# Kernel optimization log

Hardware: AMD Instinct MI355X
Metric: run time of the kernel (lower is better)

The kernel has to match this reference:

```python
import math
import jax, jax.numpy as jnp
from jax import lax
import numpy as np

D_MODEL = 2048
BATCH = 8
SEQ = 2048
DEPTH = 4
DEC_BATCH = 32
DEC_SEQ = 64
PAST_LEN = 1024

CHUNK = 64
D_MIX = D_MODEL
A_HEADS = 4
A_HEAD_DIM = 128
A_WIDTH = A_HEADS * A_HEAD_DIM
IDX_HEADS = 16
IDX_DIM = 64
DSA_TOPK = 256
B_HEADS = 4
B_HEAD_DIM = 128
B_WIDTH = B_HEADS * B_HEAD_DIM
B_PREV_CHUNKS = 8
B_WIN = B_PREV_CHUNKS * CHUNK
REL_CLIP = 128
C_WIDTH = D_MIX - A_WIDTH - B_WIDTH
C_HEAD_DIM = 64
C_HEADS = C_WIDTH // C_HEAD_DIM
C_GROUPS = 4
C_STATE = 128
CONV_W = 4
CONV_DIM = C_WIDTH + 2 * C_GROUPS * C_STATE
D_FF = 4 * D_MODEL
ROPE_THETA = 500000.0
EPS = 1e-5

_COLS = (A_WIDTH, A_WIDTH, A_WIDTH, IDX_HEADS * IDX_DIM, IDX_DIM, IDX_HEADS,
         B_WIDTH, B_WIDTH, B_WIDTH,
         C_WIDTH, CONV_DIM, C_HEADS)
SPLIT_OFFSETS = tuple(int(v) for v in np.cumsum(_COLS)[:-1])
IN_COLS = int(sum(_COLS))


def rms_norm(x, w):
    x32 = x.astype(jnp.float32)
    y = x32 * lax.rsqrt(jnp.mean(x32 * x32, axis=-1, keepdims=True) + EPS)
    return y.astype(x.dtype) * w


def partial_rope(x, pos):
    d = x.shape[-1]
    rot = d // 4
    half = rot // 2
    inv = ROPE_THETA ** (-jnp.arange(half, dtype=jnp.float32) * 2.0 / rot)
    ang = pos.astype(jnp.float32)[:, None] * inv[None, :]
    cos = jnp.cos(ang)[None, :, None, :]
    sin = jnp.sin(ang)[None, :, None, :]
    x32 = x.astype(jnp.float32)
    x1, x2 = x32[..., :half], x32[..., half:rot]
    out = jnp.concatenate([x1 * cos - x2 * sin, x2 * cos + x1 * sin, x32[..., rot:]], axis=-1)
    return out.astype(x.dtype)


def dsa_select_attend(q, qi, wi, k, v, ki, limit, topk):
    S = k.shape[1]
    d = q.shape[-1]
    idx_logits = jnp.einsum('bqhd,bsd->bqhs', qi, ki).astype(jnp.float32) * IDX_DIM ** -0.5
    score = jnp.einsum('bqhs,bqh->bqs', jax.nn.relu(idx_logits), wi.astype(jnp.float32))
    admissible = jnp.arange(S) < limit
    score = jnp.where(admissible[None, None, :], score, -jnp.inf)
    _, sel = lax.top_k(score, topk)
    valid = sel < limit
    kg = jax.vmap(lambda kk, ii: kk[ii])(k, sel)
    vg = jax.vmap(lambda vv, ii: vv[ii])(v, sel)
    logits = jnp.einsum('bqhd,bqkhd->bhqk', q, kg).astype(jnp.float32) * d ** -0.5
    logits = jnp.where(valid[:, None, :, :], logits, -jnp.inf)
    p = jax.nn.softmax(logits, axis=-1).astype(v.dtype)
    return jnp.einsum('bhqk,bqkhd->bqhd', p, vg)


def dsa_prompt(q, qi, wi, k, v, ki):
    b, t = q.shape[:2]
    nc = t // CHUNK
    topk = min(DSA_TOPK, t // 4)

    def one_chunk(c):
        s0 = c * CHUNK
        sl = lambda a: lax.dynamic_slice_in_dim(a, s0, CHUNK, axis=1)
        return dsa_select_attend(sl(q), sl(qi), sl(wi), k, v, ki, s0 + CHUNK, topk)

    o = lax.map(one_chunk, jnp.arange(nc))
    return jnp.moveaxis(o, 0, 1).reshape(b, t, A_HEADS, A_HEAD_DIM)


def dsa_sample(q, qi, wi, k, v, ki):
    L = k.shape[1]
    topk = min(DSA_TOPK, L // 4)

    def one_seq(a):
        return dsa_select_attend(*[z[None] for z in a], L, topk)[0]

    return lax.map(one_seq, (q, qi, wi, k, v, ki))


def rel_bias(table, rel):
    return table[:, jnp.clip(rel, -REL_CLIP, REL_CLIP) + REL_CLIP]


def band_attn_prompt(q, k, v, table):
    b, t, h, d = q.shape
    nc = t // CHUNK
    nb = B_PREV_CHUNKS + 1
    qc = q.reshape(b, nc, CHUNK, h, d)
    pad = ((0, 0), (B_WIN, 0), (0, 0), (0, 0))
    kc = jnp.pad(k, pad).reshape(b, nc + B_PREV_CHUNKS, CHUNK, h, d)
    vc = jnp.pad(v, pad).reshape(b, nc + B_PREV_CHUNKS, CHUNK, h, d)
    band_idx = jnp.arange(nc)[:, None] + jnp.arange(nb)[None, :]
    kb = kc[:, band_idx].reshape(b, nc, nb * CHUNK, h, d)
    vb = vc[:, band_idx].reshape(b, nc, nb * CHUNK, h, d)
    j = jnp.arange(nb * CHUNK)
    rel = (B_WIN + jnp.arange(CHUNK))[:, None] - j[None, :]
    valid = (jnp.arange(nc)[:, None] * CHUNK - B_WIN + j[None, :]) >= 0
    logits = jnp.einsum('bcqhd,bckhd->bchqk', qc, kb).astype(jnp.float32) * d ** -0.5
    logits = logits + rel_bias(table, rel).astype(jnp.float32)[None, None]
    logits = jnp.where(valid[None, :, None, None, :], logits, -jnp.inf)
    p = jax.nn.softmax(logits, axis=-1).astype(v.dtype)
    o = jnp.einsum('bchqk,bckhd->bcqhd', p, vb)
    return o.reshape(b, t, h, d)


def band_attn_sample(q, k_new, v_new, k_buf, v_buf, table):
    t = q.shape[1]
    d = q.shape[-1]
    nbuf = k_buf.shape[1]
    k = jnp.concatenate([k_buf, k_new], axis=1)
    v = jnp.concatenate([v_buf, v_new], axis=1)
    rel = (nbuf + jnp.arange(t))[:, None] - jnp.arange(nbuf + t)[None, :]
    logits = jnp.einsum('bqhd,bkhd->bhqk', q, k).astype(jnp.float32) * d ** -0.5
    logits = logits + rel_bias(table, rel).astype(jnp.float32)[None]
    p = jax.nn.softmax(logits, axis=-1).astype(v.dtype)
    return jnp.einsum('bhqk,bkhd->bqhd', p, v)


def causal_dwconv(x, buf, w, bias):
    t = x.shape[1]
    xp = jnp.concatenate([buf, x], axis=1)
    y = bias + xp[:, 0:t] * w[0]
    for j in range(1, CONV_W):
        y = y + xp[:, j:j + t] * w[j]
    return y, xp[:, -(CONV_W - 1):]


def segsum(a):
    T = a.shape[-1]
    cs = jnp.cumsum(a, axis=-1)
    seg = cs[..., :, None] - cs[..., None, :]
    mask = jnp.tril(jnp.ones((T, T), dtype=bool))
    return jnp.where(mask, seg, -jnp.inf)


def ssd_scan(x, dt, a, bm, cm, h0, block):
    b, L, H, P = x.shape
    nc = L // block
    xd = (x * dt[..., None]).reshape(b, nc, block, H, P)
    ad = (dt * a).reshape(b, nc, block, H).transpose(0, 3, 1, 2)
    bm = bm.reshape(b, nc, block, H, -1)
    cm = cm.reshape(b, nc, block, H, -1)
    a_cs = jnp.cumsum(ad, axis=-1)
    decay_in = jnp.exp(segsum(ad))
    cb = jnp.einsum('bclhn,bcshn->bhcls', cm, bm)
    y_diag = jnp.einsum('bhcls,bcshp->bclhp', cb * decay_in, xd)
    decay_to_end = jnp.exp(a_cs[..., -1:] - a_cs)
    chunk_states = jnp.einsum('bclhn,bhcl,bclhp->bchpn', bm, decay_to_end, xd)
    states = jnp.concatenate([h0[:, None], chunk_states], axis=1)
    chunk_decay = jnp.exp(segsum(jnp.pad(a_cs[..., -1], ((0, 0), (0, 0), (1, 0)))))
    states = jnp.einsum('bhzc,bchpn->bzhpn', chunk_decay, states)
    h_in, h_last = states[:, :-1], states[:, -1]
    y_off = jnp.einsum('bclhn,bchpn,bhcl->bclhp', cm, h_in, jnp.exp(a_cs))
    return (y_diag + y_off).reshape(b, L, H, P), h_last


def ssd_mixer(z, xbc, dt_raw, conv_buf, h0, conv_w, conv_b, dt_bias, a_log, d_skip, gate_norm, block):
    f32 = jnp.float32
    b, t = z.shape[:2]
    xbc_c, new_buf = causal_dwconv(xbc, conv_buf, conv_w, conv_b)
    xbc_c = jax.nn.silu(xbc_c)
    xs, bs, cs = jnp.split(xbc_c, [C_WIDTH, C_WIDTH + C_GROUPS * C_STATE], axis=-1)
    rep = C_HEADS // C_GROUPS
    xs = xs.reshape(b, t, C_HEADS, C_HEAD_DIM).astype(f32)
    bs = jnp.repeat(bs.reshape(b, t, C_GROUPS, C_STATE).astype(f32), rep, axis=2)
    cs = jnp.repeat(cs.reshape(b, t, C_GROUPS, C_STATE).astype(f32), rep, axis=2)
    dt = jax.nn.softplus(dt_raw.astype(f32) + dt_bias.astype(f32))
    a = -jnp.exp(a_log.astype(f32))
    y, h_last = ssd_scan(xs, dt, a, bs, cs, h0.astype(f32), block)
    y = (y + d_skip.astype(f32)[:, None] * xs).reshape(b, t, C_WIDTH)
    g = (y * jax.nn.silu(z.astype(f32))).reshape(b, t, C_GROUPS, C_WIDTH // C_GROUPS)
    g = g * lax.rsqrt(jnp.mean(g * g, axis=-1, keepdims=True) + EPS)
    out = g.reshape(b, t, C_WIDTH).astype(z.dtype) * gate_norm
    return out, h_last.astype(z.dtype), new_buf


def trunk_layer(x, pos, lw, past):
    (norm1, w_in, w_out, b_rel, conv_w, conv_b, dt_bias, a_log, d_skip, gate_norm,
     norm2, w_up, w_down) = lw
    b, t, _ = x.shape
    h = rms_norm(x, norm1)
    proj = jnp.einsum('btd,de->bte', h, w_in)
    aq, ak, av, iq, ik, iw, bq, bk, bv, cz, cxbc, cdt = jnp.split(proj, SPLIT_OFFSETS, axis=-1)
    aq = partial_rope(aq.reshape(b, t, A_HEADS, A_HEAD_DIM), pos)
    ak = partial_rope(ak.reshape(b, t, A_HEADS, A_HEAD_DIM), pos)
    av = av.reshape(b, t, A_HEADS, A_HEAD_DIM)
    iq = partial_rope(iq.reshape(b, t, IDX_HEADS, IDX_DIM), pos)
    ik = partial_rope(ik.reshape(b, t, 1, IDX_DIM), pos)[:, :, 0]
    iw = iw * IDX_HEADS ** -0.5
    bq = bq.reshape(b, t, B_HEADS, B_HEAD_DIM)
    bk = bk.reshape(b, t, B_HEADS, B_HEAD_DIM)
    bv = bv.reshape(b, t, B_HEADS, B_HEAD_DIM)
    if past is None:
        o_a = dsa_prompt(aq, iq, iw, ak, av, ik)
        o_b = band_attn_prompt(bq, bk, bv, b_rel)
        conv_buf = jnp.zeros((b, CONV_W - 1, CONV_DIM), x.dtype)
        h0 = jnp.zeros((b, C_HEADS, C_HEAD_DIM, C_STATE), jnp.float32)
        block = CHUNK
        nkeep = min(B_WIN, t)
        b_k_rows, b_v_rows = bk[:, t - nkeep:], bv[:, t - nkeep:]
    else:
        pk, pv, pki, pbk, pbv, ph, pconv = past
        o_a = dsa_sample(aq, iq, iw,
                         jnp.concatenate([pk, ak], axis=1),
                         jnp.concatenate([pv, av], axis=1),
                         jnp.concatenate([pki, ik], axis=1))
        o_b = band_attn_sample(bq, bk, bv, pbk, pbv, b_rel)
        conv_buf, h0, block = pconv, ph, t
        b_k_rows, b_v_rows = bk, bv
    o_c, h_last, conv_new = ssd_mixer(cz, cxbc, cdt, conv_buf, h0, conv_w, conv_b,
                                      dt_bias, a_log, d_skip, gate_norm, block)
    mix = jnp.concatenate([o_a.reshape(b, t, A_WIDTH), o_b.reshape(b, t, B_WIDTH), o_c], axis=-1)
    x = x + jnp.einsum('bte,ed->btd', mix, w_out)
    u = jax.nn.relu(jnp.einsum('btd,df->btf', rms_norm(x, norm2), w_up))
    x = x + jnp.einsum('btf,fd->btd', jnp.square(u), w_down)
    return x, (ak, av, ik, b_k_rows, b_v_rows, h_last, conv_new)


def stack_states(states):
    return [jnp.stack([s[i] for s in states], axis=0) for i in range(7)]


def setup_inputs(seed: int = 0) -> dict:
    key = jax.random.key(seed)
    ks = jax.random.split(key, 24)
    f32 = jnp.float32
# ... rest of the reference not shown
```

## Files before the change

kernel.hip:

```cpp
#include <hip/hip_runtime.h>
#include <cstdio>
#include <cstdint>
#include <cstddef>
namespace pg8 {
#define PG8_LAS __attribute__((address_space(3)))
typedef unsigned short bf16_t;
typedef short bf16x8 __attribute__((ext_vector_type(8)));
typedef float f32x4 __attribute__((ext_vector_type(4)));
typedef unsigned u32x4 __attribute__((ext_vector_type(4)));
constexpr int BM = 256, BK = 64, HALF = 128, HTB = HALF * BK * 2  , STAGE_BYTES = 8 * HTB, NXCD = 8, WGM = 8;

__host__ __device__ __forceinline__ int lds_byte(int r, int c) { const int st = (r >> 4) * 2 + (c >> 5), rr = r & 15, cc = c & 31, ob = rr * 64 + cc * 2; return st * 1024 + (ob ^ (((ob >> 9) & 1) << 5)); }
__host__ __device__ __forceinline__ void stage_rc(int b, int& R, int& C) { const int st = b / 1024, sb = b % 1024, swz = sb ^ (((sb >> 9) & 1) << 5); R = (st >> 1) * 16 + swz / 64; C = (st & 1) * 32 + (swz % 64) / 2; }
__host__ __device__ __forceinline__ int perm32(int rho) { const int n = rho >> 4, i = rho & 15; return 8 * (i >> 2) + 4 * n + (i & 3); }

struct Unit { int pm, pn; };
struct Gemm { const bf16_t* A; const bf16_t* Bt; int M, N, K; };

struct StaticOrder {
    int nM, nN, nwg, G, c;
    __host__ __device__ void init(int M, int N, int G_, int c_) { nM = M / BM; nN = N / BM; nwg = nM * nN; G = G_; c = c_; }
    __host__ __device__ bool next(int i, Unit& u) const {
        const long L = (long)i * G + c; if (L >= nwg) return false;
        int wgid = (int)L; { const int q = nwg / NXCD, r = nwg % NXCD, xcd = wgid % NXCD, off = wgid / NXCD; wgid = (xcd < r ? xcd * (q + 1) : r * (q + 1) + (xcd - r) * q) + off; }
        const int nig = WGM * nN, gid = wgid / nig, fm = gid * WGM, gsz = (nM - fm) < WGM ? (nM - fm) : WGM;
        u.pm = fm + ((wgid % nig) % gsz); u.pn = (wgid % nig) / gsz; return true;
    }
    __device__ __forceinline__ void a_ready(const Unit&) const {}
    __device__ __forceinline__ void done(const Unit&) const {}
};

typedef float f32x2_t __attribute__((ext_vector_type(2)));
typedef __bf16 bf16x2_t __attribute__((ext_vector_type(2)));
__device__ __forceinline__ unsigned cvt_pk_bf16(float lo, float hi) { f32x2_t v = {lo, hi}; bf16x2_t b = __builtin_convertvector(v, bf16x2_t); return __builtin_bit_cast(unsigned, b); }

template <int ACT  > struct EpiBf16 {
    static constexpr bool PERM = true, AFTER_DRAIN = false;
    bf16_t* O; int ldc;
    __device__ __forceinline__ void operator()(const f32x4 (&acc)[2][2][4][2], const Unit& u, int wr, int wc, int fr, int fq) const {
        const int row0 = u.pm * BM + wr * 64 + fr; const int col0 = u.pn * BM + wc * 32 + 8 * fq;
#pragma unroll
        for (int ai = 0; ai < 2; ++ai)
#pragma unroll
            for (int m = 0; m < 4; ++m) { bf16_t* rowp = O + (size_t)(row0 + ai * HALF + m * 16) * ldc + col0;
#pragma unroll
                for (int bj = 0; bj < 2; ++bj) { f32x4 v0 = acc[ai][bj][m][0], v1 = acc[ai][bj][m][1];
                    if (ACT == 1) {
#pragma unroll
                        for (int j = 0; j < 4; ++j) { const float a = v0[j] > 0.f ? v0[j] : 0.f, b = v1[j] > 0.f ? v1[j] : 0.f; v0[j] = a * a; v1[j] = b * b; } }
// ... 2 lines not shown
    }
};
struct EpiResF32 {
    static constexpr bool PERM = false, AFTER_DRAIN = false;
    float* X; int ldc;
    __device__ __forceinline__ void operator()(const f32x4 (&acc)[2][2][4][2], const Unit& u, int wr, int wc, int fr, int fq) const {
        const int row0 = u.pm * BM + wr * 64 + fr, col0 = u.pn * BM + wc * 32 + 4 * fq;
#pragma unroll
        for (int ai = 0; ai < 2; ++ai)
#pragma unroll
            for (int m = 0; m < 4; ++m) { float* rowp = X + (size_t)(row0 + ai * HALF + m * 16) * ldc + col0;
                f32x4 b[2][2];
#pragma unroll
                for (int bj = 0; bj < 2; ++bj)
#pragma unroll
                    for (int n = 0; n < 2; ++n) b[bj][n] = *(const f32x4*)(rowp + bj * HALF + n * 16);
#pragma unroll
                for (int bj = 0; bj < 2; ++bj)
#pragma unroll
                    for (int n = 0; n < 2; ++n) *(f32x4*)(rowp + bj * HALF + n * 16) = b[bj][n] + acc[ai][bj][m][n];
                asm volatile("" ::: "memory"); }
    }
};
template <class Epi, class Sched, bool ALIGN_EPI = false, bool SP2 = false>
__device__ __forceinline__ void gemm_phase(PG8_LAS unsigned char* lds, const Gemm g, const Sched& S, const Epi& E) {
    int tid_ = threadIdx.x; asm volatile("" : "+v"(tid_));
    const int tid = tid_, wid = __builtin_amdgcn_readfirstlane(tid >> 6), lane = tid & 63, wr = wid >> 2, wc = wid & 3, fr = lane & 15, fq = lane >> 4;
    const int K = g.K, nt = K / BK;
    unsigned voffA[2], voffB[2];
#pragma unroll
    for (int i = 0; i < 2; ++i) { int R, C; stage_rc(tid * 16 + i * 8192, R, C); const int Rb = Epi::PERM ? ((R & ~31) + perm32(R & 31)) : R;
        voffA[i] = (unsigned)(R * K + C) * 2u; voffB[i] = (unsigned)(Rb * K + C) * 2u; }
    const size_t kstep = (size_t)(BK * 2);
    const size_t hstep = (size_t)HALF * K * 2;
    const size_t tstep = 2 * hstep;
    const unsigned ldsw = (unsigned)wid * 1024u;
    const int aoff = lds_byte(wr * 64 + fr, fq * 8), boff = lds_byte(wc * 32 + fr, fq * 8);
#define PG8_SA(b, h) (((b) * 2 + (h)) * HTB)
#define PG8_SB(b, h) ((4 + (b) * 2 + (h)) * HTB)
#define PG8_STAGE(bufoff, gbase, voff) do { _Pragma("unroll") for (int _i = 0; _i < 2; ++_i) \
        __builtin_amdgcn_global_load_lds((const unsigned*)((const char*)(gbase) + (voff)[_i]), (PG8_LAS unsigned*)(lds + (bufoff) + ldsw + _i * 8192), 16, 0, 0); } while (0)
#define PG8_LDA(dst, b, h) do { _Pragma("unroll") for (int m = 0; m < 4; ++m) _Pragma("unroll") for (int k = 0; k < 2; ++k) dst[m][k] = *(const PG8_LAS bf16x8*)(lds + PG8_SA(b, h) + aoff + m * 2048 + k * 1024); } while (0)
#define PG8_LDB(dst, b, h) do { _Pragma("unroll") for (int n = 0; n < 2; ++n) _Pragma("unroll") for (int k = 0; k < 2; ++k) dst[n][k] = *(const PG8_LAS bf16x8*)(lds + PG8_SB(b, h) + boff + n * 2048 + k * 1024); } while (0)
#define PG8_MMA(ai, bj, At, Bt) do { __builtin_amdgcn_s_setprio(1); _Pragma("unroll") for (int m = 0; m < 4; ++m) _Pragma("unroll") for (int n = 0; n < 2; ++n) _Pragma("unroll") for (int k = 0; k < 2; ++k) \
        acc[ai][bj][m][n] = __builtin_amdgcn_mfma_f32_16x16x32_bf16(Bt[n][k], At[m][k], acc[ai][bj][m][n], 0, 0, 0); __builtin_amdgcn_s_setprio(0); } while (0)
#define PG8_WAIT_V(n) asm volatile("s_waitcnt vmcnt(" #n ")" ::: "memory")
#define PG8_WAIT_L(n) asm volatile("s_waitcnt lgkmcnt(" #n ")" ::: "memory")
#define PG8_BAR __builtin_amdgcn_s_barrier()
#define PG8_SCHED __builtin_amdgcn_sched_barrier(0)
    Unit cur, nxt; int ui = 0;
    if (!S.next(0, cur)) return;
    f32x4 acc[2][2][4][2];
#pragma unroll
    for (int a = 0; a < 2; ++a)
#pragma unroll
        for (int b = 0; b < 2; ++b)
#pragma unroll
            for (int m = 0; m < 4; ++m)
#pragma unroll
                for (int n = 0; n < 2; ++n) acc[a][b][m][n] = (f32x4){0.f, 0.f, 0.f, 0.f};
    bf16x8 At[4][2], B0[2][2], B1[2][2];
    const char* cA = (const char*)g.A + (size_t)cur.pm * tstep; const char* cB = (const char*)g.Bt + (size_t)cur.pn * tstep;
    S.a_ready(cur);
    if constexpr (SP2) {
        PG8_STAGE(PG8_SB(0, 0), cB, voffB); PG8_STAGE(PG8_SB(0, 1), cB + hstep, voffB); PG8_STAGE(PG8_SA(0, 0), cA, voffA); PG8_STAGE(PG8_SA(0, 1), cA + hstep, voffA);
        if (wr == 1) PG8_BAR;
        PG8_WAIT_V(2); PG8_BAR;
        PG8_STAGE(PG8_SB(1, 0), cB + kstep, voffB); PG8_STAGE(PG8_SA(1, 0), cA + kstep, voffA); PG8_STAGE(PG8_SB(1, 1), cB + hstep + kstep, voffB);
        PG8_WAIT_V(6); PG8_BAR;
    } else {
        PG8_STAGE(PG8_SB(0, 0), cB, voffB); PG8_STAGE(PG8_SA(0, 0), cA, voffA); PG8_STAGE(PG8_SB(0, 1), cB + hstep, voffB); PG8_STAGE(PG8_SA(0, 1), cA + hstep, voffA);
        if (wr == 1) PG8_BAR;
        PG8_WAIT_V(4); PG8_BAR;
        PG8_STAGE(PG8_SB(1, 0), cB + kstep, voffB); PG8_STAGE(PG8_SA(1, 0), cA + kstep, voffA); PG8_STAGE(PG8_SB(1, 1), cB + hstep + kstep, voffB);
        PG8_WAIT_V(6); PG8_BAR;
    }
    for (;;) {
        const bool has_next = S.next(ui + 1, nxt);
        const char* nA = has_next ? (const char*)g.A + (size_t)nxt.pm * tstep : cA; const char* nB = has_next ? (const char*)g.Bt + (size_t)nxt.pn * tstep : cB;
        for (int t = 0; t < nt; t += 2) {
            const bool last = (t == nt - 2);
            const char* a1 = cA + (size_t)(t + 1) * kstep;
            const char* a2 = last ? nA : cA + (size_t)(t + 2) * kstep; const char* b2 = last ? nB : cB + (size_t)(t + 2) * kstep;
            const char* a3 = a2 + kstep; const char* b3 = b2 + kstep;
            if (last && has_next) S.a_ready(nxt);
            if constexpr (SP2) {
            PG8_LDB(B0, 0, 0); PG8_LDB(B1, 0, 1); PG8_SCHED; PG8_LDA(At, 0, 0); PG8_STAGE(PG8_SA(1, 1), a1 + hstep, voffA);
            PG8_WAIT_V(8); PG8_WAIT_L(0); PG8_BAR; PG8_MMA(0, 0, At, B0); PG8_MMA(0, 1, At, B1); PG8_BAR; PG8_SCHED;
            PG8_LDA(At, 0, 1); PG8_STAGE(PG8_SB(0, 0), b2, voffB); PG8_STAGE(PG8_SB(0, 1), b2 + hstep, voffB); PG8_STAGE(PG8_SA(0, 0), a2, voffA);
            PG8_WAIT_V(8); PG8_WAIT_L(0); PG8_BAR; PG8_MMA(1, 0, At, B0); PG8_MMA(1, 1, At, B1); PG8_BAR; PG8_SCHED;
            PG8_LDB(B0, 1, 0); PG8_LDB(B1, 1, 1); PG8_SCHED; PG8_LDA(At, 1, 0); PG8_STAGE(PG8_SA(0, 1), a2 + hstep, voffA);
            PG8_WAIT_V(8); PG8_WAIT_L(0); PG8_BAR; PG8_MMA(0, 0, At, B0); PG8_MMA(0, 1, At, B1); PG8_BAR; PG8_SCHED;
            PG8_LDA(At, 1, 1); PG8_STAGE(PG8_SB(1, 0), b3, voffB); PG8_STAGE(PG8_SB(1, 1), b3 + hstep, voffB); PG8_STAGE(PG8_SA(1, 0), a3, voffA);
            PG8_WAIT_V(8); PG8_WAIT_L(0); PG8_BAR; PG8_MMA(1, 0, At, B0); PG8_MMA(1, 1, At, B1); PG8_BAR; PG8_SCHED;
            } else {
            PG8_LDB(B0, 0, 0); PG8_SCHED; PG8_LDA(At, 0, 0); PG8_STAGE(PG8_SA(1, 1), a1 + hstep, voffA);
            PG8_WAIT_L(8); PG8_BAR; PG8_WAIT_L(0); PG8_MMA(0, 0, At, B0); PG8_BAR; PG8_SCHED;
            PG8_LDB(B1, 0, 1); PG8_STAGE(PG8_SB(0, 0), b2, voffB);
            PG8_BAR; PG8_WAIT_L(0); PG8_MMA(0, 1, At, B1); PG8_BAR;
            PG8_LDA(At, 0, 1); PG8_STAGE(PG8_SA(0, 0), a2, voffA);
            PG8_BAR; PG8_WAIT_L(0); PG8_MMA(1, 0, At, B0); PG8_BAR; PG8_SCHED;
            PG8_STAGE(PG8_SB(0, 1), b2 + hstep, voffB);
// ... 200 lines not shown
DI bf16* w_up_t(const Ctx& C, int l)  { return (bf16*)(C.ws + WS_W + (size_t)l * W_LAYER_B + W_IN_B + W_OUT_B); }
DI bf16* w_dn_t(const Ctx& C, int l)  { return (bf16*)(C.ws + WS_W + (size_t)l * W_LAYER_B + W_IN_B + W_OUT_B + W_UP_B); }

DI int q_next(const Ctx& C, unsigned* head) {
    volatile LAS int* slot = (volatile LAS int*)(C.lds + LDSCTL_OFF + 64);
    __syncthreads();
    if (C.tid == 0) *slot = (int)__hip_atomic_fetch_add(head, 1u, __ATOMIC_RELAXED, __HIP_MEMORY_SCOPE_AGENT);
    __syncthreads();
    return *slot;
}

DI void p0_transpose_item(const float* W, int K, int N, bf16* WT, LAS float* scr, int item, int lane) {
    const int nblk = N / 32, kb = item / nblk, nb = item % nblk, k0 = 64 * kb, n0 = 32 * nb;
#pragma unroll 8
    for (int i = 0; i < 32; ++i) { const int kk = 2 * i + (lane >> 5); scr[kk * 33 + (lane & 31)] = W[(size_t)(k0 + kk) * N + n0 + (lane & 31)]; }
    asm volatile("s_waitcnt lgkmcnt(0)" ::: "memory");
    const int c = lane & 7;
#pragma unroll
    for (int j = 0; j < 4; ++j) { const int n = (lane >> 3) + 8 * j; const LAS float* s = scr + (8 * c) * 33 + n;
        u32x4 o; o.x = pk2(s[0 * 33], s[1 * 33]); o.y = pk2(s[2 * 33], s[3 * 33]); o.z = pk2(s[4 * 33], s[5 * 33]); o.w = pk2(s[6 * 33], s[7 * 33]);
        *(u32x4*)(WT + (size_t)(n0 + n) * K + k0 + 8 * c) = o; }
    asm volatile("s_waitcnt lgkmcnt(0)" ::: "memory");
}
DI void rms_row(const float* src, float* xcopy, const float* w, bf16* outb, float* outf, int lane) {
    f32x4 v[8]; float ss = 0.f;
#pragma unroll
    for (int j = 0; j < 8; ++j) { v[j] = ((const f32x4*)src)[lane + 64 * j]; ss += (v[j].x * v[j].x + v[j].y * v[j].y) + (v[j].z * v[j].z + v[j].w * v[j].w); }
    if (xcopy) {
#pragma unroll
        for (int j = 0; j < 8; ++j) ((f32x4*)xcopy)[lane + 64 * j] = v[j];
    }
    ss = wave_sum(ss);
    const float rs = 1.0f / sqrtf(ss * (1.0f / DM) + EPS);
#pragma unroll
    for (int j = 0; j < 8; ++j) { const f32x4 wv = ((const f32x4*)w)[lane + 64 * j]; const f32x4 o = v[j] * rs * wv;
        if (outb) { u32x2 p; p.x = pk2(o.x, o.y); p.y = pk2(o.z, o.w); ((u32x2*)outb)[lane + 64 * j] = p; }
        if (outf) ((f32x4*)outf)[lane + 64 * j] = o; }
}
DI void sincos_tab(float ang, float& c, float& s) {
    const double a = (double)ang; const double kq = rint(a * 0.63661977236758134308); const double x = a - kq * 1.57079632679489661923; const double x2 = x * x;
    const double sn = x * (1.0 + x2 * (-1.0 / 6 + x2 * (1.0 / 120 + x2 * (-1.0 / 5040 + x2 * (1.0 / 362880 + x2 * (-1.0 / 39916800 + x2 * (1.0 / 6227020800.0)))))));
    const double cn = 1.0 + x2 * (-0.5 + x2 * (1.0 / 24 + x2 * (-1.0 / 720 + x2 * (1.0 / 40320 + x2 * (-1.0 / 3628800 + x2 * (1.0 / 479001600 + x2 * (-1.0 / 87178291200.0)))))));
    const int q = ((int)kq) & 3;
    const double cc = (q == 0) ? cn : (q == 1) ? -sn : (q == 2) ? -cn : sn;
    const double sc = (q == 0) ? sn : (q == 1) ? cn : (q == 2) ? -sn : -cn;
    c = (float)cc; s = (float)sc;
}
DI void p0_prologue(const Ctx& C, const Args& A) {
    LAS float* scr = (LAS float*)(C.lds + C.wave * 16384);
    const int gw = C.bid * NWAVES + C.wave, NGW = C.G * NWAVES;
// ... 184 lines not shown
                const bf16x8 vt = __builtin_shufflevector(lo, hi, 0, 1, 2, 3, 4, 5, 6, 7);
                o[d] = mfma32(vt, pf[s2], o[d]);
            }
        if (tile + 1 < tile_hi) { ATT_VSTORE(cur ^ 1); if (tile + 2 < tile_hi) ATT_VLOAD(tile + 2); }
        __syncthreads();
    }
#undef ATT_KLOAD
#undef ATT_VLOAD
#undef ATT_VSTORE
    const float inv = 1.0f / lsum;
    bf16* orow = Op + (size_t)q * ostride + head * 128 + 4 * hh;
#pragma unroll
    for (int d = 0; d < 4; ++d)
#pragma unroll
        for (int g = 0; g < 4; ++g) { u32x2 p; p.x = pk2(o[d][4 * g] * inv, o[d][4 * g + 1] * inv); p.y = pk2(o[d][4 * g + 2] * inv, o[d][4 * g + 3] * inv);
            *(u32x2*)(orow + 32 * d + 8 * g) = p; }
}

DI unsigned fkey(float f) { const unsigned u = __float_as_uint(f); return (u & 0x80000000u) ? ~u : (u | 0x80000000u); }
template <int NR>
DI void topk_pair(const float* SCq  , LAS unsigned* SELa  , int NT, int r, int hh, int lane) {
    unsigned v[NR];
#pragma unroll
    for (int i = 0; i < NR; ++i) { const float f = (i < NT) ? __hip_atomic_load(SCq + i * 32 + r, __ATOMIC_RELAXED, __HIP_MEMORY_SCOPE_AGENT) : -INFINITY; v[i] = fkey(f); }
    unsigned T = 0u;
#pragma unroll 1
    for (int bit = 31; bit >= 8; --bit) {
        const unsigned cand = T | (1u << bit); unsigned cnt = 0u;
#pragma unroll
        for (int i = 0; i < NR; ++i) asm("v_cmp_ge_u32 vcc, %1, %2\n\tv_addc_co_u32 %0, vcc, 0, %0, vcc" : "+v"(cnt) : "v"(v[i]), "v"(cand) : "vcc");
        unsigned t0 = 0u, t1 = 0u;
#pragma unroll
        for (int b = 0; b < 7; ++b) { const unsigned long long mk = __ballot((cnt >> b) & 1u); t0 += (unsigned)__popc((unsigned)mk) << b; t1 += (unsigned)__popc((unsigned)(mk >> 32)) << b; }
        if ((hh ? t1 : t0) >= 256u) T = cand;
    }
#pragma unroll
    for (int i = 0; i < NR; ++i) { unsigned long long mk = __ballot(v[i] >= T); if (i >= NT) mk = 0ull;
        if (lane == 0) { SELa[i] = (unsigned)mk; SELa[64 + i] = (unsigned)(mk >> 32); } }
}
DI void dsa_unit(const Ctx& C, int l, int u) {
    int lane = C.lane; asm volatile("" : "+v"(lane));
    const int w = C.wave, r = lane & 31, hh = lane >> 5;
    const bf16* PROJ = ws_bf(C, WS_PU);
    int qrow0, NT, limit; KVSrc S; const bf16* ik0; const bf16* ik1; int iks0, ikn0;
    if (u < 256) { const int c = 31 - (u >> 3), b = u & 7; qrow0 = b * SEQ + c * 64; NT = 2 * (c + 1); limit = 64 * (c + 1);
        const bf16* base = PROJ + (size_t)(b * SEQ) * INP;
        S.k0 = base + C_AK; S.v0 = base + C_AV; S.s0 = INP; S.n0 = limit; S.k1 = S.k0; S.v1 = S.v0; S.s1 = INP;
        ik0 = base + C_IK; iks0 = INP; ikn0 = limit; ik1 = ik0;
    } else { const int b = u - 256; qrow0 = NTP + b * DSEQ; NT = (PAST + DSEQ) / 32; limit = PAST + DSEQ;
        const bf16* nb = PROJ + (size_t)qrow0 * INP;
        S.k0 = ws_bf(C, WS_CAK) + (size_t)b * PAST * 512; S.v0 = ws_bf(C, WS_CAV) + (size_t)b * PAST * 512; S.s0 = 512; S.n0 = PAST; S.k1 = nb + C_AK; S.v1 = nb + C_AV; S.s1 = INP;
        ik0 = ws_bf(C, WS_CKI) + (size_t)b * PAST * 64; iks0 = 64; ikn0 = PAST; ik1 = nb + C_IK;
    }
    float* SC = ws_f(C, WS_SC) + (size_t)C.bid * 64 * 2048;
    LAS unsigned* SEL = (LAS unsigned*)(C.lds + ATT_SEL);
    if (limit > 256) {
#pragma unroll 1
    for (int pass = 0; pass < 2; ++pass) {
        bf16x8 af[2][4]; float wt[2][16];
#pragma unroll
        for (int np = 0; np < 2; ++np) { const int pp = pass * 2 + np;
            const bf16* ap = PROJ + (size_t)(qrow0 + 8 * w + 2 * pp + (r >> 4)) * INP + C_IQ + (r & 15) * 64 + 8 * hh;
#pragma unroll
            for (int ks = 0; ks < 4; ++ks) af[np][ks] = *(const bf16x8*)(ap + 16 * ks);
#pragma unroll
            for (int i = 0; i < 16; ++i) { const int qi = 8 * w + 2 * pp + (i >> 3), hd = (i & 3) + 8 * ((i >> 2) & 1) + 4 * hh;
                wt[np][i] = bf2f(PROJ[(size_t)(qrow0 + qi) * INP + C_IW + hd]) * (0.25f * 0.125f); } }
        bf16x8 bk[4], bn[4];
#define IDX_LOAD(dst_, tile_) do { const int key_ = (tile_) * 32 + r; const bf16* kp_ = (key_ < ikn0 ? ik0 + (size_t)key_ * iks0 : ik1 + (size_t)(key_ - ikn0) * INP) + 8 * hh; \
            _Pragma("unroll") for (int ks_ = 0; ks_ < 4; ++ks_) dst_[ks_] = *(const bf16x8*)(kp_ + 16 * ks_); } while (0)
        IDX_LOAD(bn, 0);
#pragma unroll 1
        for (int tile = 0; tile < NT; ++tile) {
#pragma unroll
            for (int ks = 0; ks < 4; ++ks) bk[ks] = bn[ks];
            if (tile + 1 < NT) IDX_LOAD(bn, tile + 1);
#pragma unroll
            for (int np = 0; np < 2; ++np) {
                f32x16 acc;
#pragma unroll
                for (int i = 0; i < 16; ++i) acc[i] = 0.f;
#pragma unroll
                for (int ks = 0; ks < 4; ++ks) acc = mfma32(af[np][ks], bk[ks], acc);
                float p0 = 0.f, p1 = 0.f;
#pragma unroll
                for (int i = 0; i < 8; ++i) { p0 += fmaxf(acc[i], 0.f) * wt[np][i]; p1 += fmaxf(acc[8 + i], 0.f) * wt[np][8 + i]; }
                const float t0 = p0 + __shfl_xor(p0, 32), t1 = p1 + __shfl_xor(p1, 32);
                const int ql = 8 * w + 2 * (pass * 2 + np) + hh;
                SC[(size_t)ql * 2048 + tile * 32 + r] = hh ? t1 : t0;
            }
        }
    }
#undef IDX_LOAD
    asm volatile("s_waitcnt vmcnt(0)" ::: "memory");
#pragma unroll 1
    for (int pp = 0; pp < 4; ++pp) {
        const float* SCq = SC + (size_t)(8 * w + 2 * pp + hh) * 2048; LAS unsigned* SELa = SEL + (8 * w + 2 * pp) * 64;
        if (NT <= 16) topk_pair<16>(SCq, SELa, NT, r, hh, lane);
        else if (NT <= 32) topk_pair<32>(SCq, SELa, NT, r, hh, lane);
        else if (NT <= 48) topk_pair<48>(SCq, SELa, NT, r, hh, lane);
        else topk_pair<64>(SCq, SELa, NT, r, hh, lane);
    }
    } else {
        for (int i = lane; i < 8 * 64; i += 64) SEL[8 * w * 64 + i] = ((i & 63) < NT) ? 0xffffffffu : 0u;
    }
    __syncthreads();
    attn_unit<0>(C, PROJ + (size_t)qrow0 * INP + C_AQ, INP, S, 0, NT, ws_bf(C, WS_MIX) + (size_t)qrow0 * DM, DM);
}

DI void band_unit(const Ctx& C, const Args& A, int l, int u) {
    const bf16* PROJ = ws_bf(C, WS_PU);
    int qrow0, tlo; KVSrc S;
    if (u < 256) { const int c = 31 - (u >> 3), b = u & 7; qrow0 = b * SEQ + c * 64; tlo = c < 8 ? (8 - c) * 2 : 0;
        const bf16* base = PROJ + ((ptrdiff_t)b * SEQ + c * 64 - BWIN) * INP;
        S.k0 = base + C_BK; S.v0 = base + C_BV; S.s0 = INP; S.n0 = BWIN + 64; S.k1 = S.k0; S.v1 = S.v0; S.s1 = INP;
    } else { const int b = u - 256; qrow0 = NTP + b * DSEQ; tlo = 0;
        const bf16* nb = PROJ + (size_t)qrow0 * INP;
        S.k0 = ws_bf(C, WS_CBK) + (size_t)b * BWIN * 512; S.v0 = ws_bf(C, WS_CBV) + (size_t)b * BWIN * 512; S.s0 = 512; S.n0 = BWIN; S.k1 = nb + C_BK; S.v1 = nb + C_BV; S.s1 = INP;
    }
    LAS float* bt = (LAS float*)(C.lds + ATT_SEL);
    const float* brel = A.in[12] + (size_t)l * 4 * 257;
    for (int i = C.tid; i < 4 * 257; i += NTHR) bt[i] = brel[i];
    __syncthreads();
    attn_unit<1>(C, PROJ + (size_t)qrow0 * INP + C_BQ, INP, S, tlo, (BWIN + 64) / 32, ws_bf(C, WS_MIX) + (size_t)qrow0 * DM + 512, DM);
}

DI void ssd_unit(const Ctx& C, const Args& A, int l, int row0, int nchunks, int h, const float* h0, float* hout) {
    int tid = C.tid, lane = C.lane; asm volatile("" : "+v"(tid), "+v"(lane));
    const int w = C.wave, r = lane & 31, hh = lane >> 5, g = h >> 2;
// ... 85 lines not shown
            for (int k = 0; k < 8; ++k) { const float yy = y[k] + dsk * xraw[k]; y[k] = yy * z[k] / (1.f + __expf(-z[k])); }
            float* gp = G + (size_t)(rbase + erow) * 1024 + h * 64 + ech * 8;
            ((f32x4*)gp)[0] = (f32x4){y[0], y[1], y[2], y[3]}; ((f32x4*)gp)[1] = (f32x4){y[4], y[5], y[6], y[7]};
        }
    }
#undef SSD_LOAD
    if (w >= 4) { const int nb = w - 4;
#pragma unroll
        for (int pb = 0; pb < 2; ++pb)
#pragma unroll
            for (int i = 0; i < 16; ++i) hout[(32 * pb + crow(i, hh)) * 128 + 32 * nb + r] = Hacc[pb][i]; }
}

DI void gate_norm_phase(const Ctx& C, const Args& A, int l) {
    const int gw = C.bid * NWAVES + C.wave, NGW = C.G * NWAVES; const float* gn = A.in[18] + (size_t)l * 1024;
    for (int m = gw; m < NTOK; m += NGW) { const float* grow = ws_f(C, WS_G) + (size_t)m * 1024; bf16* orow = ws_bf(C, WS_MIX) + (size_t)m * DM + 1024;
#pragma unroll
        for (int g = 0; g < 4; ++g) { const f32x4 v = ((const f32x4*)grow)[g * 64 + C.lane]; const float ss = wave_sum((v.x * v.x + v.y * v.y) + (v.z * v.z + v.w * v.w));
            const float rs = 1.0f / sqrtf(ss * (1.0f / 256.f) + EPS); const f32x4 wv = ((const f32x4*)gn)[g * 64 + C.lane]; const f32x4 o = v * rs * wv;
            u32x2 p; p.x = pk2(o.x, o.y); p.y = pk2(o.z, o.w); ((u32x2*)orow)[g * 64 + C.lane] = p; } }
}
DI void norm_phase(const Ctx& C, const float* w, bf16* outb, float* outf) {
    const int gw = C.bid * NWAVES + C.wave, NGW = C.G * NWAVES;
    for (int m = gw; m < NTOK; m += NGW) rms_row(ws_f(C, WS_X) + (size_t)m * DM, nullptr, w, outb ? outb + (size_t)m * DM : nullptr, outf ? outf + (size_t)m * DM : nullptr, C.lane);
}

#ifndef MK_ONE_LAUNCH
#define MK_ONE_LAUNCH 1
#endif
#ifndef PHASE_MASK
#define PHASE_MASK 0xFFFF
#endif
#define EN(k) (((PHASE_MASK) >> (k)) & 1)
constexpr int PH_PER_LAYER = 9, NPHASE = 1 + DEPTH * PH_PER_LAYER;
__global__ void __launch_bounds__(NTHR, 2) fwd(Args args) {
    extern __shared__ __attribute__((aligned(16))) unsigned char lds_raw[];
    Ctx C;
    C.lds = (LAS unsigned char*)lds_raw;
    C.tid = threadIdx.x; C.lane = C.tid & 63; C.wave = __builtin_amdgcn_readfirstlane(C.tid >> 6); C.G = gridDim.x; C.bid = blockIdx.x;
    C.ws = args.ws; C.out = args.out; C.ctl = (unsigned*)(args.ws + WS_CTL);
    const Args& A = args;
    for (int u = C.tid; u < (LDS_BYTES - LDSCTL_OFF) / 4; u += NTHR) ((LAS unsigned*)(C.lds + LDSCTL_OFF))[u] = 0u;
    __syncthreads();
    const int lo = args.ph_lo, hi = args.ph_hi;
    const bool multi = (hi - lo) > 1;
    XcdBarrier bar; bar.bar = C.ctl + CW_BAR; bar.x = 0; bar.st = (volatile LAS unsigned*)(C.lds + LDSCTL_OFF);
    if (multi) bar = xcd_barrier_post(C.ctl + CW_BAR, (volatile LAS unsigned*)(C.lds + LDSCTL_OFF));
#define IN(k) (lo <= (k) && (k) < hi)
#define FRESH() do { int t_ = threadIdx.x; asm volatile("" : "+v"(t_)); C.tid = t_; C.lane = t_ & 63; int w_ = __builtin_amdgcn_readfirstlane(t_ >> 6); asm volatile("" : "+s"(w_)); C.wave = w_; } while (0)
#define SEAM(k) do { if (IN((k) + 1)) xcd_barrier(bar); } while (0)

    if (EN(0) && IN(0)) { p0_prologue(C, A);
#if defined(PROBE_P02)
        __syncthreads(); p0_prologue(C, A);
#endif
        SEAM(0); }
#pragma unroll 1
    for (int l = 0; l < DEPTH; ++l) {
        const int pb = 1 + PH_PER_LAYER * l;
        if (EN(1) && IN(pb + 0)) { FRESH();
            pg8::Gemm g{ws_bf(C, WS_H), w_in_t(C, l), NTOK, INP, DM}; pg8::StaticOrder S; S.init(NTOK, INP, C.G, C.bid);
            pg8::EpiBf16<0> E{ws_bf(C, WS_PU), INP};
            pg8::gemm_phase<pg8::EpiBf16<0>, pg8::StaticOrder, true, true>(C.lds, g, S, E);
            SEAM(pb + 0);
        }
        if (EN(2) && IN(pb + 1)) { FRESH(); m0_phase(C, A, l); SEAM(pb + 1); }
        if (IN(pb + 2)) { FRESH();
            unsigned* qh = C.ctl + CW_Q + 64 * (l * 4);
            if (EN(3)) for (;;) { const int u = q_next(C, qh); if (u >= NB * 16) break;
                ssd_unit(C, A, l, (u >> 4) * SEQ, SEQ / 64, u & 15, nullptr, C.out + OFF_P_SSM + ((size_t)(l * NB + (u >> 4)) * 16 + (u & 15)) * 8192); }
            if (EN(4)) for (;;) { const int u = q_next(C, qh + 64); if (u >= 288) break; dsa_unit(C, l, u); }
            if (EN(5)) for (;;) { const int u = q_next(C, qh + 128); if (u >= 288) break; band_unit(C, A, l, u); }
            if (EN(3)) for (;;) { const int u = q_next(C, qh + 192); if (u >= DBAT * 16) break;
                ssd_unit(C, A, l, NTP + (u >> 4) * DSEQ, 1, u & 15, A.in[7] + ((size_t)(l * DBAT + (u >> 4)) * 16 + (u & 15)) * 8192, C.out + OFF_S_SSM + ((size_t)(l * DBAT + (u >> 4)) * 16 + (u & 15)) * 8192); }
#if defined(PROBE_MIXK)
            { unsigned* qh2 = C.ctl + CW_Q + 64 * (16 + l * 4);
            if (PROBE_MIXK & 1) for (;;) { const int u = q_next(C, qh2); if (u >= NB * 16) break;
                ssd_unit(C, A, l, (u >> 4) * SEQ, SEQ / 64, u & 15, nullptr, C.out + OFF_P_SSM + ((size_t)(l * NB + (u >> 4)) * 16 + (u & 15)) * 8192); }
            if (PROBE_MIXK & 2) for (;;) { const int u = q_next(C, qh2 + 64); if (u >= 288) break; dsa_unit(C, l, u); }
            if (PROBE_MIXK & 4) for (;;) { const int u = q_next(C, qh2 + 128); if (u >= 288) break; band_unit(C, A, l, u); }
            if (PROBE_MIXK & 8) for (;;) { const int u = q_next(C, qh2 + 192); if (u >= DBAT * 16) break;
                ssd_unit(C, A, l, NTP + (u >> 4) * DSEQ, 1, u & 15, A.in[7] + ((size_t)(l * DBAT + (u >> 4)) * 16 + (u & 15)) * 8192, C.out + OFF_S_SSM + ((size_t)(l * DBAT + (u >> 4)) * 16 + (u & 15)) * 8192); } }
#endif
            SEAM(pb + 2);
        }
        if (EN(6) && IN(pb + 3)) { FRESH(); gate_norm_phase(C, A, l); SEAM(pb + 3); }
        if (EN(7) && IN(pb + 4)) { FRESH();
            pg8::Gemm g{ws_bf(C, WS_MIX), w_out_t(C, l), NTOK, DM, DM}; pg8::StaticOrder S; S.init(NTOK, DM, C.G, C.bid);
            pg8::EpiResF32 E{ws_f(C, WS_X), DM};
            pg8::gemm_phase<pg8::EpiResF32, pg8::StaticOrder, true, true>(C.lds, g, S, E);
            SEAM(pb + 4);
        }
        if (EN(8) && IN(pb + 5)) { FRESH(); norm_phase(C, A.in[19] + (size_t)l * DM, ws_bf(C, WS_H), nullptr); SEAM(pb + 5); }
        if (EN(9) && IN(pb + 6)) { FRESH();
            pg8::Gemm g{ws_bf(C, WS_H), w_up_t(C, l), NTOK, DFF, DM}; pg8::StaticOrder S; S.init(NTOK, DFF, C.G, C.bid);
            pg8::EpiBf16<1> E{ws_bf(C, WS_PU), DFF};
            pg8::gemm_phase<pg8::EpiBf16<1>, pg8::StaticOrder, true, true>(C.lds, g, S, E);
#if defined(PROBE_UP2)
            __syncthreads(); pg8::gemm_phase<pg8::EpiBf16<1>, pg8::StaticOrder, true, true>(C.lds, g, S, E);
#endif
            SEAM(pb + 6);
        }
        if (EN(10) && IN(pb + 7)) { FRESH();
            pg8::Gemm g{ws_bf(C, WS_PU), w_dn_t(C, l), NTOK, DM, DFF}; pg8::StaticOrder S; S.init(NTOK, DM, C.G, C.bid);
            pg8::EpiResF32 E{ws_f(C, WS_X), DM};
            pg8::gemm_phase<pg8::EpiResF32, pg8::StaticOrder, true, true>(C.lds, g, S, E);
            SEAM(pb + 7);
        }
        if (EN(8) && IN(pb + 8)) { FRESH();
            if (l + 1 < DEPTH) norm_phase(C, A.in[9] + (size_t)(l + 1) * DM, ws_bf(C, WS_H), nullptr);
            else norm_phase(C, A.in[22], nullptr, C.out);
            SEAM(pb + 8);
        }
    }
#undef IN
#undef SEAM
}

extern "C" void kernel_launch(void* const* d_in, const int* in_sizes, int n_in, void* d_out, int out_size, void* d_ws, size_t ws_size, hipStream_t stream) {
    static int grid = 0;
    if (grid == 0) {
        if (n_in != 23 || in_sizes[0] != NTP * DM || (size_t)out_size != OUT_TOTAL || ws_size < WS_END) {
            fprintf(stderr, "kernel_launch: unexpected shapes (n_in %d, in0 %d, out %d, ws %zu; need ws >= %zu); nothing launched\n", n_in, n_in > 0 ? in_sizes[0] : -1, out_size, ws_size, (size_t)WS_END); grid = -1; return; }
        int dev = 0, cus = 0, per_cu = 0;
        if (hipGetDevice(&dev) != hipSuccess || hipDeviceGetAttribute(&cus, hipDeviceAttributeMultiprocessorCount, dev) != hipSuccess) { fprintf(stderr, "kernel_launch: device query failed\n"); grid = -1; return; }
        if (hipFuncSetAttribute((const void*)fwd, hipFuncAttributeMaxDynamicSharedMemorySize, LDS_BYTES) != hipSuccess) { fprintf(stderr, "kernel_launch: hipFuncSetAttribute failed\n"); grid = -1; return; }
        if (hipOccupancyMaxActiveBlocksPerMultiprocessor(&per_cu, (const void*)fwd, NTHR, LDS_BYTES) != hipSuccess || per_cu < 1)
            fprintf(stderr, "kernel_launch: note: occupancy query reports %d workgroups per CU\n", per_cu);
        (void)hipGetLastError();
// ... 17 lines not shown
```

Measured before the change: 10.95 ms.

## Split-K the sample-token rows of out/down projections with partial-sum reduction in RMSNorm

The W_out and W_down residual GEMMs are split into two parts. Prompt rows use the normal tile order. The sample rows run a 4-way split-K schedule: the kq==0 slice adds into the residual, and the other three slices write fp32 partials to a workspace. The following norm phase sums those partials into x for sample rows and writes the result back. This targets the small decode token block, which has too few tiles to fill the device. The cost is extra partial-buffer traffic and an added barrier between the two sub-GEMMs. The change also replaces the atomic loads in topk with plain loads plus an acquire fence, and adds REP_* repeat macros for probing.

```diff
diff --git a/kernel.hip b/kernel.hip
--- a/kernel.hip
+++ b/kernel.hip
@@ -14,8 +14,8 @@
 __host__ __device__ __forceinline__ void stage_rc(int b, int& R, int& C) { const int st = b / 1024, sb = b % 1024, swz = sb ^ (((sb >> 9) & 1) << 5); R = (st >> 1) * 16 + swz / 64; C = (st & 1) * 32 + (swz % 64) / 2; }
 __host__ __device__ __forceinline__ int perm32(int rho) { const int n = rho >> 4, i = rho & 15; return 8 * (i >> 2) + 4 * n + (i & 3); }
 
-struct Unit { int pm, pn; };
-struct Gemm { const bf16_t* A; const bf16_t* Bt; int M, N, K; };
+struct Unit { int pm, pn, kq; };
+struct Gemm { const bf16_t* A; const bf16_t* Bt; int M, N, K, ld; };
 
 struct StaticOrder {
     int nM, nN, nwg, G, c;
@@ -24,7 +24,18 @@
         const long L = (long)i * G + c; if (L >= nwg) return false;
         int wgid = (int)L; { const int q = nwg / NXCD, r = nwg % NXCD, xcd = wgid % NXCD, off = wgid / NXCD; wgid = (xcd < r ? xcd * (q + 1) : r * (q + 1) + (xcd - r) * q) + off; }
         const int nig = WGM * nN, gid = wgid / nig, fm = gid * WGM, gsz = (nM - fm) < WGM ? (nM - fm) : WGM;
-        u.pm = fm + ((wgid % nig) % gsz); u.pn = (wgid % nig) / gsz; return true;
+        u.pm = fm + ((wgid % nig) % gsz); u.pn = (wgid % nig) / gsz; u.kq = 0; return true;
+    }
+    __device__ __forceinline__ void a_ready(const Unit&) const {}
+    __device__ __forceinline__ void done(const Unit&) const {}
+};
+
+struct SplitOrder {
+    int pm0, npm, nN, nsplit, G, c;
+    __host__ __device__ void init(int pm0_, int npm_, int nN_, int nsplit_, int G_, int c_) { pm0 = pm0_; npm = npm_; nN = nN_; nsplit = nsplit_; G = G_; c = c_; }
+    __host__ __device__ bool next(int i, Unit& u) const {
+        const long L = (long)i * G + c; if (L >= (long)npm * nN * nsplit) return false;
+        const int w = (int)L; u.kq = w % nsplit; u.pn = (w / nsplit) % nN; u.pm = pm0 + w / (nsplit * nN); return true;
     }
     __device__ __forceinline__ void a_ready(const Unit&) const {}
     __device__ __forceinline__ void done(const Unit&) const {}
@@ -73,17 +84,51 @@
                 asm volatile("" ::: "memory"); }
     }
 };
+
+struct EpiSplitRes {
+    static constexpr bool PERM = false, AFTER_DRAIN = false;
+    float* X; int ldc; float* P; size_t pstride; int row0;
+    __device__ __forceinline__ void operator()(const f32x4 (&acc)[2][2][4][2], const Unit& u, int wr, int wc, int fr, int fq) const {
+        const int rowa = u.pm * BM + wr * 64 + fr, col0 = u.pn * BM + wc * 32 + 4 * fq;
+        if (u.kq == 0) {
+#pragma unroll
+            for (int ai = 0; ai < 2; ++ai)
+#pragma unroll
+                for (int m = 0; m < 4; ++m) { float* rowp = X + (size_t)(rowa + ai * HALF + m * 16) * ldc + col0;
+                    f32x4 b[2][2];
+#pragma unroll
+                    for (int bj = 0; bj < 2; ++bj)
+#pragma unroll
+                        for (int n = 0; n < 2; ++n) b[bj][n] = *(const f32x4*)(rowp + bj * HALF + n * 16);
+#pragma unroll
+                    for (int bj = 0; bj < 2; ++bj)
+#pragma unroll
+                        for (int n = 0; n < 2; ++n) *(f32x4*)(rowp + bj * HALF + n * 16) = b[bj][n] + acc[ai][bj][m][n];
+                    asm volatile("" ::: "memory"); }
+        } else {
+            float* base = P + (size_t)(u.kq - 1) * pstride;
+#pragma unroll
+            for (int ai = 0; ai < 2; ++ai)
+#pragma unroll
+                for (int m = 0; m < 4; ++m) { float* rowp = base + (size_t)(rowa - row0 + ai * HALF + m * 16) * ldc + col0;
+#pragma unroll
+                    for (int bj = 0; bj < 2; ++bj)
+#pragma unroll
+                        for (int n = 0; n < 2; ++n) *(f32x4*)(rowp + bj * HALF + n * 16) = acc[ai][bj][m][n]; }
+        }
+    }
+};
 template <class Epi, class Sched, bool ALIGN_EPI = false, bool SP2 = false>
 __device__ __forceinline__ void gemm_phase(PG8_LAS unsigned char* lds, const Gemm g, const Sched& S, const Epi& E) {
     int tid_ = threadIdx.x; asm volatile("" : "+v"(tid_));
     const int tid = tid_, wid = __builtin_amdgcn_readfirstlane(tid >> 6), lane = tid & 63, wr = wid >> 2, wc = wid & 3, fr = lane & 15, fq = lane >> 4;
-    const int K = g.K, nt = K / BK;
+    const int K = g.K, nt = K / BK, ld = g.ld;
     unsigned voffA[2], voffB[2];
 #pragma unroll
     for (int i = 0; i < 2; ++i) { int R, C; stage_rc(tid * 16 + i * 8192, R, C); const int Rb = Epi::PERM ? ((R & ~31) + perm32(R & 31)) : R;
-        voffA[i] = (unsigned)(R * K + C) * 2u; voffB[i] = (unsigned)(Rb * K + C) * 2u; }
+        voffA[i] = (unsigned)(R * ld + C) * 2u; voffB[i] = (unsigned)(Rb * ld + C) * 2u; }
     const size_t kstep = (size_t)(BK * 2);
-    const size_t hstep = (size_t)HALF * K * 2;
+    const size_t hstep = (size_t)HALF * ld * 2;
     const size_t tstep = 2 * hstep;
     const unsigned ldsw = (unsigned)wid * 1024u;
     const int aoff = lds_byte(wr * 64 + fr, fq * 8), boff = lds_byte(wc * 32 + fr, fq * 8);
@@ -111,7 +156,7 @@
 #pragma unroll
                 for (int n = 0; n < 2; ++n) acc[a][b][m][n] = (f32x4){0.f, 0.f, 0.f, 0.f};
     bf16x8 At[4][2], B0[2][2], B1[2][2];
-    const char* cA = (const char*)g.A + (size_t)cur.pm * tstep; const char* cB = (const char*)g.Bt + (size_t)cur.pn * tstep;
+    const char* cA = (const char*)g.A + (size_t)cur.pm * tstep + (size_t)cur.kq * K * 2; const char* cB = (const char*)g.Bt + (size_t)cur.pn * tstep + (size_t)cur.kq * K * 2;
     S.a_ready(cur);
     if constexpr (SP2) {
         PG8_STAGE(PG8_SB(0, 0), cB, voffB); PG8_STAGE(PG8_SB(0, 1), cB + hstep, voffB); PG8_STAGE(PG8_SA(0, 0), cA, voffA); PG8_STAGE(PG8_SA(0, 1), cA + hstep, voffA);
@@ -128,7 +173,7 @@
     }
     for (;;) {
         const bool has_next = S.next(ui + 1, nxt);
-        const char* nA = has_next ? (const char*)g.A + (size_t)nxt.pm * tstep : cA; const char* nB = has_next ? (const char*)g.Bt + (size_t)nxt.pn * tstep : cB;
+        const char* nA = has_next ? (const char*)g.A + (size_t)nxt.pm * tstep + (size_t)nxt.kq * K * 2 : cA; const char* nB = has_next ? (const char*)g.Bt + (size_t)nxt.pn * tstep + (size_t)nxt.kq * K * 2 : cB;
         for (int t = 0; t < nt; t += 2) {
             const bool last = (t == nt - 2);
             const char* a1 = cA + (size_t)(t + 1) * kstep;
@@ -375,10 +420,12 @@
         *(u32x4*)(WT + (size_t)(n0 + n) * K + k0 + 8 * c) = o; }
     asm volatile("s_waitcnt lgkmcnt(0)" ::: "memory");
 }
-DI void rms_row(const float* src, float* xcopy, const float* w, bf16* outb, float* outf, int lane) {
+DI void rms_row(const float* src, float* xcopy, const float* w, bf16* outb, float* outf, int lane, const float* part = nullptr, size_t pstride = 0) {
     f32x4 v[8]; float ss = 0.f;
 #pragma unroll
-    for (int j = 0; j < 8; ++j) { v[j] = ((const f32x4*)src)[lane + 64 * j]; ss += (v[j].x * v[j].x + v[j].y * v[j].y) + (v[j].z * v[j].z + v[j].w * v[j].w); }
+    for (int j = 0; j < 8; ++j) { v[j] = ((const f32x4*)src)[lane + 64 * j];
+        if (part) { v[j] += ((const f32x4*)part)[lane + 64 * j]; v[j] += ((const f32x4*)(part + pstride))[lane + 64 * j]; v[j] += ((const f32x4*)(part + 2 * pstride))[lane + 64 * j]; }
+        ss += (v[j].x * v[j].x + v[j].y * v[j].y) + (v[j].z * v[j].z + v[j].w * v[j].w); }
     if (xcopy) {
 #pragma unroll
         for (int j = 0; j < 8; ++j) ((f32x4*)xcopy)[lane + 64 * j] = v[j];
@@ -609,7 +656,7 @@
 DI void topk_pair(const float* SCq  , LAS unsigned* SELa  , int NT, int r, int hh, int lane) {
     unsigned v[NR];
 #pragma unroll
-    for (int i = 0; i < NR; ++i) { const float f = (i < NT) ? __hip_atomic_load(SCq + i * 32 + r, __ATOMIC_RELAXED, __HIP_MEMORY_SCOPE_AGENT) : -INFINITY; v[i] = fkey(f); }
+    for (int i = 0; i < NR; ++i) { const float f = (i < NT) ? SCq[i * 32 + r] : -INFINITY; v[i] = fkey(f); }
     unsigned T = 0u;
 #pragma unroll 1
     for (int bit = 31; bit >= 8; --bit) {
@@ -642,11 +689,20 @@
     float* SC = ws_f(C, WS_SC) + (size_t)C.bid * 64 * 2048;
     LAS unsigned* SEL = (LAS unsigned*)(C.lds + ATT_SEL);
     if (limit > 256) {
+#ifndef REP_IDX
+#define REP_IDX 1
+#endif
+#ifndef REP_TOPK
+#define REP_TOPK 1
+#endif
+#ifndef REP_ATT
+#define REP_ATT 1
+#endif
 #pragma unroll 1
-    for (int pass = 0; pass < 2; ++pass) {
+    for (int pass = 0; pass < 2 * REP_IDX; ++pass) {
         bf16x8 af[2][4]; float wt[2][16];
 #pragma unroll
-        for (int np = 0; np < 2; ++np) { const int pp = pass * 2 + np;
+        for (int np = 0; np < 2; ++np) { const int pp = (pass & 1) * 2 + np;
             const bf16* ap = PROJ + (size_t)(qrow0 + 8 * w + 2 * pp + (r >> 4)) * INP + C_IQ + (r & 15) * 64 + 8 * hh;
 #pragma unroll
             for (int ks = 0; ks < 4; ++ks) af[np][ks] = *(const bf16x8*)(ap + 16 * ks);
@@ -673,15 +729,17 @@
 #pragma unroll
                 for (int i = 0; i < 8; ++i) { p0 += fmaxf(acc[i], 0.f) * wt[np][i]; p1 += fmaxf(acc[8 + i], 0.f) * wt[np][8 + i]; }
                 const float t0 = p0 + __shfl_xor(p0, 32), t1 = p1 + __shfl_xor(p1, 32);
-                const int ql = 8 * w + 2 * (pass * 2 + np) + hh;
+                const int ql = 8 * w + 2 * ((pass & 1) * 2 + np) + hh;
                 SC[(size_t)ql * 2048 + tile * 32 + r] = hh ? t1 : t0;
             }
         }
     }
 #undef IDX_LOAD
     asm volatile("s_waitcnt vmcnt(0)" ::: "memory");
+    __builtin_amdgcn_fence(__ATOMIC_ACQUIRE, "agent");
+    asm volatile("s_waitcnt vmcnt(0)" ::: "memory");
 #pragma unroll 1
-    for (int pp = 0; pp < 4; ++pp) {
+    for (int pq = 0; pq < 4 * REP_TOPK; ++pq) { const int pp = pq & 3;
         const float* SCq = SC + (size_t)(8 * w + 2 * pp + hh) * 2048; LAS unsigned* SELa = SEL + (8 * w + 2 * pp) * 64;
         if (NT <= 16) topk_pair<16>(SCq, SELa, NT, r, hh, lane);
         else if (NT <= 32) topk_pair<32>(SCq, SELa, NT, r, hh, lane);
@@ -692,6 +750,8 @@
         for (int i = lane; i < 8 * 64; i += 64) SEL[8 * w * 64 + i] = ((i & 63) < NT) ? 0xffffffffu : 0u;
     }
     __syncthreads();
+#pragma unroll 1
+    for (int rep = 0; rep < REP_ATT; ++rep)
     attn_unit<0>(C, PROJ + (size_t)qrow0 * INP + C_AQ, INP, S, 0, NT, ws_bf(C, WS_MIX) + (size_t)qrow0 * DM, DM);
 }
 
@@ -823,7 +883,8 @@
 }
 DI void norm_phase(const Ctx& C, const float* w, bf16* outb, float* outf) {
     const int gw = C.bid * NWAVES + C.wave, NGW = C.G * NWAVES;
-    for (int m = gw; m < NTOK; m += NGW) rms_row(ws_f(C, WS_X) + (size_t)m * DM, nullptr, w, outb ? outb + (size_t)m * DM : nullptr, outf ? outf + (size_t)m * DM : nullptr, C.lane);
+    for (int m = gw; m < NTOK; m += NGW) { float* xr = ws_f(C, WS_X) + (size_t)m * DM; const bool sp = m >= NTP;
+        rms_row(xr, sp ? xr : nullptr, w, outb ? outb + (size_t)m * DM : nullptr, outf ? outf + (size_t)m * DM : nullptr, C.lane, sp ? ws_f(C, WS_G) + (size_t)(m - NTP) * DM : nullptr, (size_t)NTS * DM); }
 }
 
 #ifndef MK_ONE_LAUNCH
@@ -860,7 +921,7 @@
     for (int l = 0; l < DEPTH; ++l) {
         const int pb = 1 + PH_PER_LAYER * l;
         if (EN(1) && IN(pb + 0)) { FRESH();
-            pg8::Gemm g{ws_bf(C, WS_H), w_in_t(C, l), NTOK, INP, DM}; pg8::StaticOrder S; S.init(NTOK, INP, C.G, C.bid);
+            pg8::Gemm g{ws_bf(C, WS_H), w_in_t(C, l), NTOK, INP, DM, DM}; pg8::StaticOrder S; S.init(NTOK, INP, C.G, C.bid);
             pg8::EpiBf16<0> E{ws_bf(C, WS_PU), INP};
             pg8::gemm_phase<pg8::EpiBf16<0>, pg8::StaticOrder, true, true>(C.lds, g, S, E);
             SEAM(pb + 0);
@@ -887,14 +948,18 @@
         }
         if (EN(6) && IN(pb + 3)) { FRESH(); gate_norm_phase(C, A, l); SEAM(pb + 3); }
         if (EN(7) && IN(pb + 4)) { FRESH();
-            pg8::Gemm g{ws_bf(C, WS_MIX), w_out_t(C, l), NTOK, DM, DM}; pg8::StaticOrder S; S.init(NTOK, DM, C.G, C.bid);
-            pg8::EpiResF32 E{ws_f(C, WS_X), DM};
-            pg8::gemm_phase<pg8::EpiResF32, pg8::StaticOrder, true, true>(C.lds, g, S, E);
+            { pg8::Gemm g{ws_bf(C, WS_MIX), w_out_t(C, l), NTP, DM, DM, DM}; pg8::StaticOrder S; S.init(NTP, DM, C.G, C.bid);
+              pg8::EpiResF32 E{ws_f(C, WS_X), DM};
+              pg8::gemm_phase<pg8::EpiResF32, pg8::StaticOrder, true, true>(C.lds, g, S, E); }
+            __syncthreads();
+            { pg8::Gemm g{ws_bf(C, WS_MIX), w_out_t(C, l), NTOK, DM, DM / 4, DM}; pg8::SplitOrder S; S.init(NTP / 256, NTS / 256, DM / 256, 4, C.G, C.bid);
+              pg8::EpiSplitRes E{ws_f(C, WS_X), DM, ws_f(C, WS_G), (size_t)NTS * DM, NTP};
+              pg8::gemm_phase<pg8::EpiSplitRes, pg8::SplitOrder, true, true>(C.lds, g, S, E); }
             SEAM(pb + 4);
         }
         if (EN(8) && IN(pb + 5)) { FRESH(); norm_phase(C, A.in[19] + (size_t)l * DM, ws_bf(C, WS_H), nullptr); SEAM(pb + 5); }
         if (EN(9) && IN(pb + 6)) { FRESH();
-            pg8::Gemm g{ws_bf(C, WS_H), w_up_t(C, l), NTOK, DFF, DM}; pg8::StaticOrder S; S.init(NTOK, DFF, C.G, C.bid);
+            pg8::Gemm g{ws_bf(C, WS_H), w_up_t(C, l), NTOK, DFF, DM, DM}; pg8::StaticOrder S; S.init(NTOK, DFF, C.G, C.bid);
             pg8::EpiBf16<1> E{ws_bf(C, WS_PU), DFF};
             pg8::gemm_phase<pg8::EpiBf16<1>, pg8::StaticOrder, true, true>(C.lds, g, S, E);
 #if defined(PROBE_UP2)
@@ -903,9 +968,13 @@
             SEAM(pb + 6);
         }
         if (EN(10) && IN(pb + 7)) { FRESH();
-            pg8::Gemm g{ws_bf(C, WS_PU), w_dn_t(C, l), NTOK, DM, DFF}; pg8::StaticOrder S; S.init(NTOK, DM, C.G, C.bid);
-            pg8::EpiResF32 E{ws_f(C, WS_X), DM};
-            pg8::gemm_phase<pg8::EpiResF32, pg8::StaticOrder, true, true>(C.lds, g, S, E);
+            { pg8::Gemm g{ws_bf(C, WS_PU), w_dn_t(C, l), NTP, DM, DFF, DFF}; pg8::StaticOrder S; S.init(NTP, DM, C.G, C.bid);
+              pg8::EpiResF32 E{ws_f(C, WS_X), DM};
+              pg8::gemm_phase<pg8::EpiResF32, pg8::StaticOrder, true, true>(C.lds, g, S, E); }
+            __syncthreads();
+            { pg8::Gemm g{ws_bf(C, WS_PU), w_dn_t(C, l), NTOK, DM, DFF / 4, DFF}; pg8::SplitOrder S; S.init(NTP / 256, NTS / 256, DM / 256, 4, C.G, C.bid);
+              pg8::EpiSplitRes E{ws_f(C, WS_X), DM, ws_f(C, WS_G), (size_t)NTS * DM, NTP};
+              pg8::gemm_phase<pg8::EpiSplitRes, pg8::SplitOrder, true, true>(C.lds, g, S, E); }
             SEAM(pb + 7);
         }
         if (EN(8) && IN(pb + 8)) { FRESH();
```

After: 10.61 ms. -3.0%, faster.
